# Kernel tuning notes

Measured on AMD Instinct MI355X. Metric: run time of the kernel, lower is better.

## Reference

```python
import jax
import jax.numpy as jnp
from jax import lax
import numpy as np

D_MODEL = 1024
BATCH = 16
SEQ = 256
DEPTH = 2
DEC_BATCH = 2
DEC_SEQ = 4096
PAST_LEN = 512

GRID_W = 64
Q_BLOCK = 128
ROPE_THETA = 10000.0
EPS = 1e-6

GQA_HEADS = 8
GQA_KV_HEADS = 2
GQA_REP = GQA_HEADS // GQA_KV_HEADS
GQA_HEAD_DIM = 64
GQA_WIDTH = GQA_HEADS * GQA_HEAD_DIM
GQA_KV_WIDTH = GQA_KV_HEADS * GQA_HEAD_DIM
GLA_HEADS = 4
GLA_DK = 64
GLA_DV = 128
GLA_WIDTH = GLA_HEADS * GLA_DV
GLA_K_WIDTH = GLA_HEADS * GLA_DK
GLA_RANK = 16
GLA_NORMALIZER = 16.0
GLA_CHUNK = 64
MLA_HEADS = 4
MLA_Q_LORA = 256
MLA_KV_LORA = 256
MLA_NOPE_DIM = 64
MLA_ROPE_DIM = 32
MLA_V_DIM = 128
MLA_WIDTH = MLA_HEADS * MLA_V_DIM

IN_SPLITS = (GQA_WIDTH, GQA_KV_WIDTH, GQA_KV_WIDTH, GQA_WIDTH,
             GLA_K_WIDTH, GLA_K_WIDTH, GLA_WIDTH, GLA_WIDTH, GLA_RANK, GLA_RANK,
             MLA_Q_LORA, MLA_KV_LORA, MLA_ROPE_DIM, MLA_WIDTH,
             D_MODEL, D_MODEL, D_MODEL)
N_IN = sum(IN_SPLITS)


def rms_norm(x, g):
    xf = x.astype(jnp.float32)
    y = xf * lax.rsqrt(jnp.mean(xf * xf, axis=-1, keepdims=True) + EPS)
    return (y * g.astype(jnp.float32)).astype(x.dtype)


def rope_1d(x, pos):
    half = x.shape[-1] // 2
    freqs = ROPE_THETA ** (-jnp.arange(half, dtype=jnp.float32) / half)
    ang = pos[:, None] * freqs
    ang = ang.reshape((1, ang.shape[0]) + (1,) * (x.ndim - 3) + (half,))
    cos, sin = jnp.cos(ang), jnp.sin(ang)
    xf = x.astype(jnp.float32)
    x1, x2 = xf[..., :half], xf[..., half:]
    return jnp.concatenate([x1 * cos - x2 * sin, x1 * sin + x2 * cos], axis=-1).astype(x.dtype)


def axial_rope(x, row, col):
    h = x.shape[-1] // 2
    return jnp.concatenate([rope_1d(x[..., :h], row), rope_1d(x[..., h:], col)], axis=-1)


def block_attention(q, k, v):
    b, nq, g, r, dq = q.shape
    dv = v.shape[-1]
    scale = dq ** -0.5
    qb = q.reshape(b, nq // Q_BLOCK, Q_BLOCK, g, r, dq).swapaxes(0, 1)

    def one_block(qi):
        s = jnp.einsum('bqgrd,bkgd->bgrqk', qi, k).astype(jnp.float32) * scale
        p = jax.nn.softmax(s, axis=-1).astype(v.dtype)
        return jnp.einsum('bgrqk,bkgv->bqgrv', p, v)

    o = lax.map(one_block, qb)
    return o.swapaxes(0, 1).reshape(b, nq, g * r, dv)


def gla_chunked(q, k, v, log_a, s0):
    b, n, h, dk = q.shape
    dv = v.shape[-1]
    nc = n // GLA_CHUNK

    def chunks(t):
        return t.astype(jnp.float32).reshape((b, nc, GLA_CHUNK) + t.shape[2:]).swapaxes(0, 1)

    mask = jnp.tril(jnp.ones((GLA_CHUNK, GLA_CHUNK), dtype=bool))[None, :, :, None, None]

    def step(s, inp):
        qc, kc, vc, gc = inp
        cum = jnp.cumsum(gc, axis=1)
        last = cum[:, -1]
        o_inter = jnp.einsum('bchk,bhkv->bchv', qc * jnp.exp(cum), s)
        decay = jnp.exp(jnp.where(mask, cum[:, :, None] - cum[:, None, :], -jnp.inf))
        att = jnp.einsum('bihk,bjhk,bijhk->bhij', qc, kc, decay)
        o_intra = jnp.einsum('bhij,bjhv->bihv', att, vc)
        s_new = jnp.exp(last)[..., None] * s + jnp.einsum(
            'bjhk,bjhv->bhkv', kc * jnp.exp(last[:, None] - cum), vc)
        return s_new, o_inter + o_intra

    s_fin, o = lax.scan(step, s0.astype(jnp.float32), (chunks(q), chunks(k), chunks(v), chunks(log_a)))
    return o.swapaxes(0, 1).reshape(b, n, h, dv), s_fin


def gla_bidirectional(q, k, v, la_f, la_b, s0_f, s0_b):
    flip = lambda t: jnp.flip(t, axis=1)
    o_f, s_f = gla_chunked(q, k, v, la_f, s0_f)
    o_b, s_b = gla_chunked(flip(q), flip(k), flip(v), flip(la_b), s0_b)
    return o_f + flip(o_b), s_f, s_b


def modulation(cond, w, b):
    m = (jax.nn.silu(cond) @ w + b)[..., None, :]
    return jnp.split(m, 3, axis=-1)


def mixer(h, p, pos, cache):
    bsz, n, _ = h.shape
    z = h @ p['w_in']
    offs = [int(i) for i in np.cumsum(IN_SPLITS)[:-1]]
    (qa, ka, va, ga, qg, kg, vg, gg, rf, rb,
     qlat, kvlat, kr, gc, m1, m2, m3) = jnp.split(z, offs, axis=-1)
    is_ctx = cache is None

    qa = rms_norm(qa.reshape(bsz, n, GQA_KV_HEADS, GQA_REP, GQA_HEAD_DIM), p['g_q_norm'])
    ka = rms_norm(ka.reshape(bsz, n, GQA_KV_HEADS, GQA_HEAD_DIM), p['g_k_norm'])
    va = va.reshape(bsz, n, GQA_KV_HEADS, GQA_HEAD_DIM)
    if is_ctx:
        k_all, v_all = ka, va
    else:
        row, col = pos
        qa = axial_rope(qa, row, col)
        k_all = jnp.concatenate([cache['gqa_k'].astype(h.dtype), axial_rope(ka, row, col)], axis=1)
        v_all = jnp.concatenate([cache['gqa_v'].astype(h.dtype), va], axis=1)
    y_a = block_attention(qa, k_all, v_all).reshape(bsz, n, GQA_WIDTH)
    y_a = (y_a * jax.nn.silu(ga)) @ p['w_o_gqa']

    qg = qg.reshape(bsz, n, GLA_HEADS, GLA_DK) * (GLA_DK ** -0.5)
    kg = kg.reshape(bsz, n, GLA_HEADS, GLA_DK)
    vg = vg.reshape(bsz, n, GLA_HEADS, GLA_DV)
    la_f = jax.nn.log_sigmoid((rf @ p['w_gla_decay_fwd'] + p['b_gla_decay_fwd']).astype(jnp.float32))
    la_b = jax.nn.log_sigmoid((rb @ p['w_gla_decay_bwd'] + p['b_gla_decay_bwd']).astype(jnp.float32))
    la_f = la_f.reshape(bsz, n, GLA_HEADS, GLA_DK) / GLA_NORMALIZER
    la_b = la_b.reshape(bsz, n, GLA_HEADS, GLA_DK) / GLA_NORMALIZER
    if is_ctx:
        s0_f = jnp.zeros((bsz, GLA_HEADS, GLA_DK, GLA_DV), jnp.float32)
        s0_b = s0_f
    else:
        s0_f, s0_b = cache['gla_fwd'], cache['gla_bwd']
    o_g, s_f, s_b = gla_bidirectional(qg, kg, vg, la_f, la_b, s0_f, s0_b)
    o_g = rms_norm(o_g.astype(h.dtype), p['g_gla_out']).reshape(bsz, n, GLA_WIDTH)
    y_b = (o_g * jax.nn.silu(gg)) @ p['w_o_gla']

    cq = (rms_norm(qlat, p['g_mla_q']) @ p['w_mla_uq']).reshape(bsz, n, MLA_HEADS, MLA_NOPE_DIM + MLA_ROPE_DIM)
    q_nope, q_rope = cq[..., :MLA_NOPE_DIM], cq[..., MLA_NOPE_DIM:]
    ckv = rms_norm(kvlat, p['g_mla_kv'])
    if is_ctx:
        ckv_all, kr_all = ckv, kr
    else:
        q_rope = axial_rope(q_rope, row, col)
        kr_lat = axial_rope(kr[:, :, None, :], row, col)[:, :, 0]
        ckv_all = jnp.concatenate([cache['mla_ckv'].astype(h.dtype), ckv], axis=1)
        kr_all = jnp.concatenate([cache['mla_krope'].astype(h.dtype), kr_lat], axis=1)
    nk = ckv_all.shape[1]
    kv = (ckv_all @ p['w_mla_ukv']).reshape(bsz, nk, MLA_HEADS, MLA_NOPE_DIM + MLA_V_DIM)
    k_nope, v_c = kv[..., :MLA_NOPE_DIM], kv[..., MLA_NOPE_DIM:]
    k_c = jnp.concatenate(
        [k_nope, jnp.broadcast_to(kr_all[:, :, None, :], (bsz, nk, MLA_HEADS, MLA_ROPE_DIM))], axis=-1)
    q_c = jnp.concatenate([q_nope, q_rope], axis=-1)[:, :, :, None, :]
    y_c = block_attention(q_c, k_c, v_c).reshape(bsz, n, MLA_WIDTH)
    y_c = (y_c * jax.nn.silu(gc)) @ p['w_o_mla']

    merged = jax.nn.sigmoid(m1) * y_a + jax.nn.sigmoid(m2) * y_b + jax.nn.sigmoid(m3) * y_c
    out = merged @ p['w_out']
    ctx_tensors = (ka, va, ckv, kr, s_f, s_b) if is_ctx else None
    return out, ctx_tensors


def setup_inputs(seed: int = 0) -> dict:
    key = jax.random.key(seed)
    keys = iter(jax.random.split(key, 40))
    L, D = DEPTH, D_MODEL

    def nrm(shape, scale):
        return jax.random.normal(next(keys), shape, jnp.float32) * scale

    return {
        'x_prompt': nrm((BATCH, SEQ, D), 1.0),
        'x_sample': nrm((DEC_BATCH, DEC_SEQ, D), 1.0),
        'cache_gqa_k': nrm((DEC_BATCH, DEPTH, PAST_LEN, GQA_KV_HEADS, GQA_HEAD_DIM), 1.0),
        'cache_gqa_v': nrm((DEC_BATCH, DEPTH, PAST_LEN, GQA_KV_HEADS, GQA_HEAD_DIM), 1.0),
        'cache_mla_ckv': nrm((DEC_BATCH, DEPTH, PAST_LEN, MLA_KV_LORA), 1.0),
        'cache_mla_krope': nrm((DEC_BATCH, DEPTH, PAST_LEN, MLA_ROPE_DIM), 1.0),
        'state_gla_fwd': nrm((DEC_BATCH, DEPTH, GLA_HEADS, GLA_DK, GLA_DV), 0.5),
        'state_gla_bwd': nrm((DEC_BATCH, DEPTH, GLA_HEADS, GLA_DK, GLA_DV), 0.5),
        'c': nrm((DEC_BATCH, D), 1.0),
        'c_ctx': nrm((D,), 1.0),
        'w_mod': nrm((L, D, 3 * D), 0.5 * D ** -0.5),
        'b_mod': nrm((L, 3 * D), 0.02),
        'g_pre': 1.0 + nrm((L, D), 0.02),
        'g_post': 1.0 + nrm((L, D), 0.02),
        'w_in': nrm((L, D, N_IN), D ** -0.5),
        'g_q_norm': 1.0 + nrm((L, GQA_HEAD_DIM), 0.02),
        'g_k_norm': 1.0 + nrm((L, GQA_HEAD_DIM), 0.02),
        'w_gla_decay_fwd': nrm((L, GLA_RANK, GLA_K_WIDTH), GLA_RANK ** -0.5),
        'b_gla_decay_fwd': nrm((L, GLA_K_WIDTH), 0.1),
        'w_gla_decay_bwd': nrm((L, GLA_RANK, GLA_K_WIDTH), GLA_RANK ** -0.5),
        'b_gla_decay_bwd': nrm((L, GLA_K_WIDTH), 0.1),
        'g_gla_out': 1.0 + nrm((L, GLA_DV), 0.02),
        'g_mla_q': 1.0 + nrm((L, MLA_Q_LORA), 0.02),
        'g_mla_kv': 1.0 + nrm((L, MLA_KV_LORA), 0.02),
        'w_mla_uq': nrm((L, MLA_Q_LORA, MLA_HEADS * (MLA_NOPE_DIM + MLA_ROPE_DIM)), MLA_Q_LORA ** -0.5),
        'w_mla_ukv': nrm((L, MLA_KV_LORA, MLA_HEADS * (MLA_NOPE_DIM + MLA_V_DIM)), MLA_KV_LORA ** -0.5),
        'w_o_gqa': nrm((L, GQA_WIDTH, D), GQA_WIDTH ** -0.5),
        'w_o_gla': nrm((L, GLA_WIDTH, D), GLA_WIDTH ** -0.5),
        'w_o_mla': nrm((L, MLA_WIDTH, D), MLA_WIDTH ** -0.5),
        'w_out': nrm((L, D, D), D ** -0.5),
    }

# ... rest of the reference not shown
```

## Files before the change

### kernel.hip

```cpp
#include <hip/hip_runtime.h>
#include <hip/hip_cooperative_groups.h>
#include <cstdio>
namespace cg = cooperative_groups;

typedef unsigned short bfr;
typedef __attribute__((ext_vector_type(8))) short bf16x8;
typedef __attribute__((ext_vector_type(4))) float f32x4;
typedef __attribute__((ext_vector_type(4))) unsigned u32x4;
typedef __attribute__((ext_vector_type(2))) unsigned u32x2;

#define NROWS 12288
#define NCTX 4096
#define ZLD 6976
#define LDT 72
#define SMEM_SHORTS (4 * 128 * LDT)

#define C_QA 0
#define C_KA 512
#define C_VA 640
#define C_GA 768
#define C_QG 1280
#define C_KG 1536
#define C_VG 1792
#define C_GG 2304
// ... 167 lines not shown
                                        const bfr* __restrict__ Q, long ldq, int qmax, int K,
                                        f32x4 (&acc)[4][4], bfr* sm) {
  const int tid = TIDX, lane = tid & 63, wid = tid >> 6;
  const int wr = wid >> 1, wc = wid & 1;
  const int l15 = lane & 15, g = lane >> 4;
  const bfr* pp[2];
  const bfr* qp[2];
  {
    const int r0 = tid >> 2;
    const int c = (tid & 3) ^ ((tid >> 4) & 3);
#pragma unroll
    for (int i = 0; i < 2; i++) {
      int r = r0 + 64 * i;
      pp[i] = P + (long)min(r, pmax - 1) * ldp + c * 8;
      qp[i] = Q + (long)min(r, qmax - 1) * ldq + c * 8;
    }
  }
  const int nk = K >> 5;
#define GEMM_ISSUE(T)                                                    \
  do {                                                                   \
    bfr* nb_ = sm + ((T) & 3) * 8192;                                    \
    glds16(pp[0] + (T) * 32, nb_ + tid * 8);                             \
    glds16(pp[1] + (T) * 32, nb_ + 2048 + tid * 8);                      \
    glds16(qp[0] + (T) * 32, nb_ + 4096 + tid * 8);                      \
    glds16(qp[1] + (T) * 32, nb_ + 6144 + tid * 8);                      \
  } while (0)
  GEMM_ISSUE(0);
  GEMM_ISSUE(1);
  GEMM_ISSUE(2);
  const int pos = (g ^ ((l15 >> 2) & 3)) * 8;
  for (int kt = 0; kt < nk; kt++) {
    if (kt + 2 < nk) asm volatile("s_waitcnt vmcnt(8)" ::: "memory");
    else if (kt + 1 < nk) asm volatile("s_waitcnt vmcnt(4)" ::: "memory");
    else asm volatile("s_waitcnt vmcnt(0)" ::: "memory");
    __builtin_amdgcn_s_barrier();
    if (kt + 3 < nk) GEMM_ISSUE(kt + 3);
    const bfr* Ps = sm + (kt & 3) * 8192;
    const bfr* Qs = Ps + 4096;
    bf16x8 pf[4], qf[4];
#pragma unroll
    for (int m = 0; m < 4; m++) {
      pf[m] = *(const bf16x8*)(Ps + (wr * 64 + m * 16 + l15) * 32 + pos);
      qf[m] = *(const bf16x8*)(Qs + (wc * 64 + m * 16 + l15) * 32 + pos);
    }
#pragma unroll
    for (int m = 0; m < 4; m++)
#pragma unroll
      for (int n = 0; n < 4; n++) acc[m][n] = mfma16(pf[m], qf[n], acc[m][n]);
  }
#undef GEMM_ISSUE
  __syncthreads();
}

__device__ __forceinline__ void gemm256x128(const bfr* __restrict__ P, long ldp, int pmax,
                                            const bfr* __restrict__ Q, long ldq, int K,
                                            f32x4 (&acc)[8][4], bfr* sm, int mode = 0) {
  const int tid = TIDX, lane = tid & 63, wid = tid >> 6;
  const int wr = wid >> 1, wc = wid & 1;
  const int l15 = lane & 15, g = lane >> 4;
  const bfr* pp[4];
  const bfr* qp[2];
  {
    const int r0 = tid >> 2;
    const int c = (tid & 3) ^ (((tid >> 5) & 1) * 3);
#pragma unroll
    for (int i = 0; i < 4; i++) pp[i] = P + (long)min(r0 + 64 * i, pmax - 1) * ldp + c * 8;
#pragma unroll
    for (int i = 0; i < 2; i++) qp[i] = Q + (long)(r0 + 64 * i) * ldq + c * 8;
  }
  const int nk = K >> 5;
#define GEMMW_ISSUE(T)                                                   \
  do {                                                                   \
    bfr* nb_ = sm + ((T) % 3) * 12288;                                   \
    glds16(pp[0] + (T) * 32, nb_ + tid * 8);                             \
    glds16(pp[1] + (T) * 32, nb_ + 2048 + tid * 8);                      \
    glds16(pp[2] + (T) * 32, nb_ + 4096 + tid * 8);                      \
    glds16(pp[3] + (T) * 32, nb_ + 6144 + tid * 8);                      \
    glds16(qp[0] + (T) * 32, nb_ + 8192 + tid * 8);                      \
    glds16(qp[1] + (T) * 32, nb_ + 10240 + tid * 8);                     \
  } while (0)
  GEMMW_ISSUE(0);
  GEMMW_ISSUE(1);
  const int pos = (g ^ (((l15 >> 3) & 1) * 3)) * 8;
  int st = 0;
  for (int kt = 0; kt < nk; kt++) {
    if (kt + 1 < nk) asm volatile("s_waitcnt vmcnt(6)" ::: "memory");
    else asm volatile("s_waitcnt vmcnt(0)" ::: "memory");
    __builtin_amdgcn_s_barrier();
    if (kt + 2 < nk && mode != 1) GEMMW_ISSUE(kt + 2);
    const bfr* Ps = sm + st * 12288;
    const bfr* Qs = Ps + 8192;
    st = (st == 2) ? 0 : st + 1;
    if (mode == 2) continue;
    bf16x8 qf[4];
#pragma unroll
    for (int n = 0; n < 4; n++) qf[n] = *(const bf16x8*)(Qs + (wc * 64 + n * 16 + l15) * 32 + pos);
#pragma unroll
    for (int m = 0; m < 8; m++) {
      bf16x8 pf = *(const bf16x8*)(Ps + (wr * 128 + m * 16 + l15) * 32 + pos);
#pragma unroll
      for (int n = 0; n < 4; n++) acc[m][n] = mfma16(pf, qf[n], acc[m][n]);
    }
  }
#undef GEMMW_ISSUE
  __syncthreads();
}

__device__ __forceinline__ void phase_s0(const Params& p, bfr* sm) {
  const int tid = TIDX;
  float* rope = (float*)(p.ws + WS_ROPE);
  for (int idx = blockIdx.x * 256 + tid; idx < 1536; idx += gridDim.x * 256) {
    if (idx < 1024) {
      int pos = idx >> 4, i = idx & 15;
      float fr = powf(10000.f, -(float)i / 16.f);
      float a = (float)pos * fr;
      rope[idx] = cosf(a);
      rope[1024 + idx] = sinf(a);
    } else {
      int j = idx - 1024;
      int pos = j >> 3, i = j & 7;
      float fr = powf(10000.f, -(float)i / 8.f);
      float a = (float)pos * fr;
      rope[2048 + j] = cosf(a);
      rope[2560 + j] = sinf(a);
    }
  }
  float* smf = (float*)sm;
  float* modp = (float*)(p.ws + WS_MODP);
  for (int it = blockIdx.x; it < 768; it += gridDim.x) {
    int l = it / 384, rem = it % 384, cgp = rem >> 3, ks = rem & 7;
    int col = cgp * 64 + (tid & 63), kq = tid >> 6;
    const float* w = p.in[10] + (long)l * 1024 * 3072 + col;
    float a0 = 0.f, a1 = 0.f, a2 = 0.f;
    int k0 = ks * 128 + kq * 32;
#pragma unroll 8
    for (int k = k0; k < k0 + 32; k++) {
      float wv = w[(long)k * 3072];
      a0 += siluf(p.in[9][k]) * wv;
      a1 += siluf(p.in[8][k]) * wv;
      a2 += siluf(p.in[8][1024 + k]) * wv;
    }
    smf[(kq * 3 + 0) * 64 + (tid & 63)] = a0;
    smf[(kq * 3 + 1) * 64 + (tid & 63)] = a1;
    smf[(kq * 3 + 2) * 64 + (tid & 63)] = a2;
    __syncthreads();
    if (tid < 192) {
      int c = tid >> 6, cc = tid & 63;
      float s = smf[(0 * 3 + c) * 64 + cc] + smf[(1 * 3 + c) * 64 + cc] + smf[(2 * 3 + c) * 64 + cc] + smf[(3 * 3 + c) * 64 + cc];
      modp[((ks * 2 + l) * 3 + c) * 3072 + cgp * 64 + cc] = s;
    }
    __syncthreads();
  }
}

__device__ __forceinline__ void phase_s1(const Params& p) {
// ... 80 lines not shown
      float4 sc = *(const float4*)(md + 1024 + n);
      float h0 = v[i].x * rs * g.x * (1.f + sc.x) + sh.x;
      float h1 = v[i].y * rs * g.y * (1.f + sc.y) + sh.y;
      float h2 = v[i].z * rs * g.z * (1.f + sc.z) + sh.z;
      float h3 = v[i].w * rs * g.w * (1.f + sc.w) + sh.w;
      u32x2 o;
      o.x = pack2(h0, h1);
      o.y = pack2(h2, h3);
      *(u32x2*)(H + (long)row * 1024 + n) = o;
    }
  }
}

__device__ __forceinline__ unsigned xcc_id() { return (unsigned)__builtin_amdgcn_s_getreg((3 << 11) | 20) & 7u; }
template <class CountF>
__device__ __forceinline__ int xq_take(unsigned* ctr, int& q, int& tried, unsigned first, CountF cnt) {
  unsigned j = first;
  for (;;) {
    if (j < (unsigned)cnt(q)) return (q << 20) | (int)j;
    q = (q + 1) & 7;
    if (++tried >= 8) return -1;
    j = atomicAdd(ctr + q * 16, 1u);
  }
}

__device__ __forceinline__ void phase_inproj(const Params& p, int l, bfr* sm, int* s_item, int slot) {
  const bfr* H = (const bfr*)(p.ws + WS_R1);
  const bfr* W = (const bfr*)(p.ws + WS_WIN);
  bfr* Z = (bfr*)(p.ws + WS_Z);
  const int tid = TIDX;
  const int lane = tid & 63, wid = tid >> 6, wr = wid >> 1, wc = wid & 1;
  unsigned* ctr = (unsigned*)(p.ws + WS_CTR) + slot * 128;
  auto cnt = [](int q) { return 96 * ((28 * (q + 1)) / 8 - (28 * q) / 8); };
  int q = (int)xcc_id(), tried = 0;
  unsigned nxt = 0;
  if (tid == 0) nxt = atomicAdd(ctr + q * 16, 1u);
  for (;;) {
    if (tid == 0) *s_item = xq_take(ctr, q, tried, nxt, cnt);
    __syncthreads();
    const int it = *s_item;
    __syncthreads();
    if (it < 0) break;
    const int qq = it >> 20, j = it & 0xfffff;
    if (tid == 0) nxt = atomicAdd(ctr + q * 16, 1u);
    const int tn0 = (28 * qq) / 8, w = (28 * (qq + 1)) / 8 - tn0;
    const int tm = j / w, tn = tn0 + j % w;
    f32x4 acc[8][4];
#pragma unroll
    for (int a = 0; a < 8; a++)
#pragma unroll
      for (int b = 0; b < 4; b++) acc[a][b] = (f32x4){0.f, 0.f, 0.f, 0.f};
#ifdef PROBE_GMODE
    { int mode = (slot >= 6) ? PROBE_GMODE : 0; asm volatile("" : "+s"(mode));
      gemm256x128(W + (long)tn * 256 * 1024, 1024, ZLD - tn * 256, H + (long)tm * 128 * 1024, 1024, 1024, acc, sm, mode); }
#else
    gemm256x128(W + (long)tn * 256 * 1024, 1024, ZLD - tn * 256, H + (long)tm * 128 * 1024, 1024, 1024, acc, sm);
#endif
    {
      const int g = lane >> 4, l15 = lane & 15;
#pragma unroll
      for (int pi = 0; pi < 8; pi++)
#pragma unroll
        for (int qi = 0; qi < 4; qi++) {
          u32x2 o;
          o.x = pack2(acc[pi][qi][0], acc[pi][qi][1]);
          o.y = pack2(acc[pi][qi][2], acc[pi][qi][3]);
          *(u32x2*)(sm + (wc * 64 + qi * 16 + l15) * 264 + wr * 128 + pi * 16 + g * 4) = o;
        }
      __syncthreads();
      const int ncol = min(32, (ZLD - tn * 256) >> 3);
#pragma unroll
      for (int i = 0; i < 16; i++) {
        int c = tid + 256 * i;
        int row = c >> 5, c16 = c & 31;
        if (c16 < ncol)
          *(u32x4*)(Z + (long)(tm * 128 + row) * ZLD + tn * 256 + c16 * 8) = *(const u32x4*)(sm + row * 264 + c16 * 8);
      }
      __syncthreads();
    }
  }
}

__device__ __forceinline__ void unpack8(u32x4 v, float* x) {
  x[0] = lo16(v.x); x[1] = hi16(v.x); x[2] = lo16(v.y); x[3] = hi16(v.y);
  x[4] = lo16(v.z); x[5] = hi16(v.z); x[6] = lo16(v.w); x[7] = hi16(v.w);
}
__device__ __forceinline__ u32x4 pack8(const float* y) {
  u32x4 o;
  o.x = pack2(y[0], y[1]); o.y = pack2(y[2], y[3]); o.z = pack2(y[4], y[5]); o.w = pack2(y[6], y[7]);
  return o;
}

__device__ __forceinline__ void phase_rowpost(const Params& p, int l) {
  const int lane = TIDX & 63;
  bfr* Z = (bfr*)(p.ws + WS_Z);
  const float* rope = (const float*)(p.ws + WS_ROPE);
  bfr* VTA = (bfr*)(p.ws + WS_VTA);
  bfr* KCA = (bfr*)(p.ws + WS_KCA);
  bfr* CKVC = (bfr*)(p.ws + WS_CKVC);
  bfr* KRC = (bfr*)(p.ws + WS_KRC);
  float* out = p.out;
  for (int row = blockIdx.x * 4 + (TIDX >> 6); row < NROWS + 1024; row += gridDim.x * 4) {
    if (row < NROWS) {
      const bool lat = row >= NCTX;
      const int bc = row >> 8, tc = row & 255;
      const int bl = (row - NCTX) >> 12, tl = (row - NCTX) & 4095;
// ... 566 lines not shown
      long ldq;
      long kbase, vbase;
      int nk, key0;
      if (tm < 32) {
        Q = Z + (long)tm * 128 * ZLD + C_KV;
        ldq = ZLD;
        int s = tm >> 1;
        key0 = (tm & 1) * 128;
        nk = 256;
        kbase = (long)s * (4 * 256 * 64);
        vbase = (long)s * 131072;
      } else {
        int r = (tm - 32) * 128;
        int b = r / 4608, within = r % 4608;
        key0 = within;
        nk = 4608;
        kbase = 16l * (4 * 256 * 64) + (long)b * (4 * 4608 * 64);
        vbase = 16l * 131072 + (long)b * (4 * 128 * 4608);
        if (within < 512) {
          Q = (const bfr*)(p.ws + WS_CKVC) + (long)(b * 512 + within) * 256;
          ldq = 256;
        } else {
          Q = Z + (long)(NCTX + b * 4096 + within - 512) * ZLD + C_KV;
          ldq = ZLD;
        }
      }
      gemm128((const bfr*)(p.ws + WS_WUKV) + (long)tn * 128 * 256, 256, 128, Q, ldq, 128, 256, acc, sm);
      bfr* KN = (bfr*)(p.ws + WS_KNOPE);
      bfr* VTC = (bfr*)(p.ws + WS_VTC);
#pragma unroll
      for (int pi = 0; pi < 4; pi++) {
        int n0 = tn * 128 + wr * 64 + pi * 16 + g * 4;
        int head = n0 / 192, w = n0 % 192;
#pragma unroll
        for (int qi = 0; qi < 4; qi++) {
          int key = key0 + wc * 64 + qi * 16 + (lane & 15);
          if (w < 64) {
            u32x2 o;
            o.x = pack2(acc[pi][qi][0], acc[pi][qi][1]);
            o.y = pack2(acc[pi][qi][2], acc[pi][qi][3]);
            *(u32x2*)(KN + kbase + ((long)head * nk + key) * 64 + w) = o;
          } else {
#pragma unroll
            for (int r = 0; r < 4; r++)
              VTC[vbase + ((long)head * 128 + (w - 64) + r) * nk + key] = f2bf(acc[pi][qi][r]);
          }
        }
      }
    }
  }
}

template <int DQ, int DV, bool MLA>
__device__ __forceinline__ void attn_item(const Params& p, int seq, int head, int qblk, bfr* sm, int dry) {
  constexpr int KLD = DQ + 8;
  constexpr int KSZ = 64 * KLD;
  constexpr int VSZ = DV * LDT;
  constexpr int BUF = KSZ + VSZ;
  constexpr int NKK = DQ / 32;
  constexpr int NDV = DV / 16;
  constexpr int NVL = DV / 32;
  const int tid = TIDX, lane = tid & 63, wid = tid >> 6, g = lane >> 4, l15 = lane & 15;
  bfr* Z = (bfr*)(p.ws + WS_Z);
  const bool lat = seq >= 16;
  const int b = seq - 16;
  const int nk = lat ? 4608 : 256;
  const int rowbase = lat ? NCTX + b * 4096 : seq * 256;
  const int nkt = nk >> 6;

  bf16x8 qf[2][NKK];
#pragma unroll
  for (int qb = 0; qb < 2; qb++) {
    int qrow = rowbase + qblk * 128 + wid * 32 + qb * 16 + l15;
    const bfr* qp = MLA ? ((const bfr*)(p.ws + WS_CQ) + (long)qrow * 384 + head * 96) : (Z + (long)qrow * ZLD + C_QA + head * 64);
#pragma unroll
    for (int kk = 0; kk < NKK; kk++) qf[qb][kk] = *(const bf16x8*)(qp + kk * 32 + g * 8);
  }

  u32x4 rk[2], rkr, rv[NVL];
  auto prefetch = [&](int kt) {
    int k0 = kt * 64;
    bool cache = lat && (k0 < 512);
    int tokrow0 = lat ? (NCTX + b * 4096 + k0 - 512) : (seq * 256 + k0);
    if (!MLA) {
      int kvh = head >> 2;
#pragma unroll
      for (int i = 0; i < 2; i++) {
        int c = tid + 256 * i;
        int kr_ = c >> 3, ch = c & 7;
        const bfr* src = cache ? ((const bfr*)(p.ws + WS_KCA) + (long)(b * 512 + k0 + kr_) * 128 + kvh * 64 + ch * 8)
                               : (Z + (long)(tokrow0 + kr_) * ZLD + C_KA + kvh * 64 + ch * 8);
        rk[i] = *(const u32x4*)src;
      }
      long vb = lat ? (16l * 32768 + (long)b * (2 * 64 * 4608)) : ((long)seq * 32768);
#pragma unroll
      for (int i = 0; i < NVL; i++) {
        int c = tid + 256 * i;
        int dv = c >> 3, ch = c & 7;
        rv[i] = *(const u32x4*)((const bfr*)(p.ws + WS_VTA) + vb + (long)(kvh * 64 + dv) * nk + k0 + ch * 8);
      }
    } else {
      long kb = lat ? (16l * (4 * 256 * 64) + (long)b * (4 * 4608 * 64)) : ((long)seq * (4 * 256 * 64));
#pragma unroll
      for (int i = 0; i < 2; i++) {
        int c = tid + 256 * i;
        int kr_ = c >> 3, ch = c & 7;
        rk[i] = *(const u32x4*)((const bfr*)(p.ws + WS_KNOPE) + kb + ((long)head * nk + k0 + kr_) * 64 + ch * 8);
      }
      {
        int kr_ = tid >> 2, ch = tid & 3;
        const bfr* src = cache ? ((const bfr*)(p.ws + WS_KRC) + (long)(b * 512 + k0 + kr_) * 32 + ch * 8)
                               : (Z + (long)(tokrow0 + kr_) * ZLD + C_KR + ch * 8);
        rkr = *(const u32x4*)src;
      }
      long vb = lat ? (16l * 131072 + (long)b * (4 * 128 * 4608)) : ((long)seq * 131072);
#pragma unroll
      for (int i = 0; i < NVL; i++) {
        int c = tid + 256 * i;
        int dv = c >> 3, ch = c & 7;
        rv[i] = *(const u32x4*)((const bfr*)(p.ws + WS_VTC) + vb + (long)(head * 128 + dv) * nk + k0 + ch * 8);
      }
    }
  };

  f32x4 o[2][NDV];
#pragma unroll
  for (int qb = 0; qb < 2; qb++)
#pragma unroll
    for (int d = 0; d < NDV; d++) o[qb][d] = (f32x4){0.f, 0.f, 0.f, 0.f};
  float mrun[2] = {0.f, 0.f};
  f32x4 lacc[2] = {(f32x4){0.f, 0.f, 0.f, 0.f}, (f32x4){0.f, 0.f, 0.f, 0.f}};
  const bf16x8 ones = (bf16x8){(short)0x3F80, (short)0x3F80, (short)0x3F80, (short)0x3F80, (short)0x3F80, (short)0x3F80, (short)0x3F80, (short)0x3F80};

  prefetch(0);
  for (int kt = 0; kt < nkt; kt++) {
    bfr* Ks = sm + (kt & 1) * BUF;
    bfr* Vs = Ks + KSZ;
#pragma unroll
    for (int i = 0; i < 2; i++) {
      int c = tid + 256 * i;
      *(u32x4*)(Ks + (c >> 3) * KLD + (c & 7) * 8) = rk[i];
    }
    if (MLA) *(u32x4*)(Ks + (tid >> 2) * KLD + 64 + (tid & 3) * 8) = rkr;
#pragma unroll
    for (int i = 0; i < NVL; i++) {
      int c = tid + 256 * i;
      *(u32x4*)(Vs + (c >> 3) * LDT + (c & 7) * 8) = rv[i];
    }
    __syncthreads();
    if (kt + 1 < nkt) prefetch(kt + 1);

    f32x4 s[2][4];
#pragma unroll
    for (int t = 0; t < 4; t++) {
      s[0][t] = (f32x4){-mrun[0], -mrun[0], -mrun[0], -mrun[0]};
      s[1][t] = (f32x4){-mrun[1], -mrun[1], -mrun[1], -mrun[1]};
      int krow = 32 * (t >> 1) + 8 * (l15 >> 2) + 4 * (t & 1) + (l15 & 3);
#pragma unroll
      for (int kk = 0; kk < NKK; kk++) {
        bf16x8 kf = *(const bf16x8*)(Ks + krow * KLD + kk * 32 + g * 8);
        s[0][t] = mfma16(kf, qf[0][kk], s[0][t]);
        s[1][t] = mfma16(kf, qf[1][kk], s[1][t]);
      }
    }
    bf16x8 pf[2][2];
#pragma unroll
    for (int qb = 0; qb < 2; qb++) {
      float mt = s[qb][0][0];
#pragma unroll
      for (int t = 0; t < 4; t++)
#pragma unroll
        for (int r = 0; r < 4; r++) mt = fmaxf(mt, s[qb][t][r]);
      mt = fmaxf(mt, __shfl_xor(mt, 16));
      mt = fmaxf(mt, __shfl_xor(mt, 32));
      const bool need = mt > 8.f;
      if (__builtin_amdgcn_ballot_w64(need) != 0ull) {
        const float dm = need ? mt : 0.f;
        const float alpha = __builtin_amdgcn_exp2f(-dm);
        mrun[qb] += dm;
        lacc[qb] *= alpha;
#pragma unroll
        for (int d = 0; d < NDV; d++) o[qb][d] *= alpha;
#pragma unroll
        for (int t = 0; t < 4; t++) s[qb][t] -= dm;
      }
#pragma unroll
      for (int t = 0; t < 4; t++)
#pragma unroll
        for (int r = 0; r < 4; r++) s[qb][t][r] = __builtin_amdgcn_exp2f(s[qb][t][r]);
#pragma unroll
      for (int sx = 0; sx < 2; sx++) {
        u32x4 u;
        u.x = pack2(s[qb][2 * sx][0], s[qb][2 * sx][1]);
        u.y = pack2(s[qb][2 * sx][2], s[qb][2 * sx][3]);
        u.z = pack2(s[qb][2 * sx + 1][0], s[qb][2 * sx + 1][1]);
        u.w = pack2(s[qb][2 * sx + 1][2], s[qb][2 * sx + 1][3]);
        pf[qb][sx] = *(bf16x8*)&u;
      }
    }
#pragma unroll
    for (int d = 0; d < NDV; d++) {
#pragma unroll
      for (int sx = 0; sx < 2; sx++) {
        bf16x8 vf = *(const bf16x8*)(Vs + (d * 16 + l15) * LDT + sx * 32 + g * 8);
        o[0][d] = mfma16(vf, pf[0][sx], o[0][d]);
        o[1][d] = mfma16(vf, pf[1][sx], o[1][d]);
      }
    }
#pragma unroll
    for (int sx = 0; sx < 2; sx++) {
      lacc[0] = mfma16(ones, pf[0][sx], lacc[0]);
      lacc[1] = mfma16(ones, pf[1][sx], lacc[1]);
    }
  }
  __syncthreads();
#pragma unroll
  for (int qb = 0; qb < 2; qb++) {
    float inv = 1.f / lacc[qb][0];
    int qrow = rowbase + qblk * 128 + wid * 32 + qb * 16 + l15;
    bfr* gp = Z + (long)qrow * ZLD + (MLA ? C_GC : C_GA) + head * DV + g * 4;
#pragma unroll
    for (int d = 0; d < NDV; d++) {
      u32x2 gr = *(const u32x2*)(gp + d * 16);
      float y0 = o[qb][d][0] * inv * siluf(lo16(gr.x));
      float y1 = o[qb][d][1] * inv * siluf(hi16(gr.x));
      float y2 = o[qb][d][2] * inv * siluf(lo16(gr.y));
      float y3 = o[qb][d][3] * inv * siluf(hi16(gr.y));
      u32x2 ov;
      ov.x = pack2(y0, y1);
      ov.y = pack2(y2, y3);
      if (!dry) *(u32x2*)(gp + d * 16) = ov;
    }
  }
}

__device__ __forceinline__ void phase_mixers(const Params& p, int l, bfr* sm, int* s_item, int dry) {
  unsigned* ctr = (unsigned*)(p.ws + WS_CTR) + (2 + l + 2 * dry) * 128;
  auto cnt = [](int) { return 180; };
  int q = (int)xcc_id(), tried = 0;
  for (;;) {
    if (TIDX == 0) {
      unsigned first = atomicAdd(ctr + q * 16, 1u);
      *s_item = xq_take(ctr, q, tried, first, cnt);
    }
    __syncthreads();
    const int it = *s_item;
    __syncthreads();
    if (it < 0) break;
    const int x = it >> 20, j = it & 0xfffff;
    int kind, a0, a1, a2, a3 = 0;
    if (j < 4) {
      int idx = x * 4 + j;
      kind = 3; a0 = idx >> 4; a1 = (idx >> 2) & 3; a2 = (idx >> 1) & 1; a3 = idx & 1;
    } else if (j < 36) {
      kind = 1; a0 = 16 + (x >> 2); a1 = x & 3; a2 = j - 4;
    } else if (j < 100) {
      int i = j - 36;
      kind = 2; a0 = 16 + (x >> 2); a1 = ((x >> 1) & 1) * 4 + (x & 1) * 2 + (i >> 5); a2 = i & 31;
    } else if (j < 132) {
      int i = j - 100;
      kind = 0; a0 = 2 * x + (i >> 4); a1 = (i >> 2) & 3; a2 = (i >> 1) & 1; a3 = i & 1;
    } else if (j < 148) {
      int i = j - 132;
      kind = 1; a0 = 2 * x + (i >> 3); a1 = (i >> 1) & 3; a2 = i & 1;
    } else {
      int i = j - 148;
      kind = 2; a0 = 2 * x + (i >> 4); a1 = (i >> 1) & 7; a2 = i & 1;
    }
#ifdef PROBE_MIXKIND
    if (dry && ((PROBE_MIXKIND == 1) != (kind == 0 || kind == 3))) continue;
#endif
    if (kind == 0) gla_item<64>(p, l, a0, a1, a2, a3, sm);
    else if (kind == 3) gla_chain_item(p, l, a0, a1, a2, a3, sm);
    else if (kind == 1) attn_item<96, 128, true>(p, a0, a1, a2, sm, dry);
    else attn_item<64, 64, false>(p, a0, a1, a2, sm, dry);
  }
}

__device__ __forceinline__ void phase_gla_out(const Params& p, int l) {
  const int lane = TIDX & 63;
  bfr* Z = (bfr*)(p.ws + WS_Z);
  const bfr* OF = (const bfr*)(p.ws + WS_R1);
  const bfr* OB = OF + (long)NROWS * 512;
  for (int row = blockIdx.x * 4 + (TIDX >> 6); row < NROWS; row += gridDim.x * 4) {
    float a[8], c[8], gt[8];
    unpack8(*(const u32x4*)(OF + (long)row * 512 + lane * 8), a);
    unpack8(*(const u32x4*)(OB + (long)row * 512 + lane * 8), c);
    bfr* gp = Z + (long)row * ZLD + C_GG + lane * 8;
    unpack8(*(const u32x4*)gp, gt);
    float ss = 0.f;
#pragma unroll
    for (int e = 0; e < 8; e++) {
      a[e] = bf2f(f2bf(a[e] + c[e]));
      ss += a[e] * a[e];
    }
    ss += __shfl_xor(ss, 1); ss += __shfl_xor(ss, 2); ss += __shfl_xor(ss, 4); ss += __shfl_xor(ss, 8);
    float rs = rsqrtf(ss * (1.f / 128.f) + 1e-6f);
    const float* gg = p.in[21] + l * 128 + (lane & 15) * 8;
#pragma unroll
    for (int e = 0; e < 8; e++) a[e] = a[e] * rs * gg[e] * siluf(gt[e]);
    *(u32x4*)gp = pack8(a);
  }
}

__device__ __forceinline__ void phase_merge(const Params& p, bfr* sm) {
  bfr* Z = (bfr*)(p.ws + WS_Z);
  bfr* MG = (bfr*)(p.ws + WS_R1);
  const int lane = TIDX & 63, wid = TIDX >> 6, wr = wid >> 1, wc = wid & 1, g = lane >> 4;
  for (int t = blockIdx.x; t < 96 * 8; t += gridDim.x) {
    int tn = t & 7, tm = t >> 3;
    f32x4 totl[4][4];
#pragma unroll
    for (int a = 0; a < 4; a++)
#pragma unroll
      for (int b = 0; b < 4; b++) totl[a][b] = (f32x4){0.f, 0.f, 0.f, 0.f};
#pragma unroll 1
    for (int seg = 0; seg < 3; seg++) {
      f32x4 acc[4][4];
#pragma unroll
      for (int a = 0; a < 4; a++)
#pragma unroll
        for (int b = 0; b < 4; b++) acc[a][b] = (f32x4){0.f, 0.f, 0.f, 0.f};
      int ycol = seg == 0 ? C_GA : (seg == 1 ? C_GG : C_GC);
      int mcol = C_M1 + seg * 1024;
      const bfr* W = (const bfr*)(p.ws + WS_WOA + (unsigned long)seg * 1048576ul) + (long)tn * 128 * 512;
      gemm128(W, 512, 128, Z + (long)tm * 128 * ZLD + ycol, ZLD, 128, 512, acc, sm);
#pragma unroll
      for (int pi = 0; pi < 4; pi++) {
        int n0 = tn * 128 + wr * 64 + pi * 16 + g * 4;
#pragma unroll
        for (int qi = 0; qi < 4; qi++) {
          int tok = tm * 128 + wc * 64 + qi * 16 + (lane & 15);
          u32x2 mr = *(const u32x2*)(Z + (long)tok * ZLD + mcol + n0);
          totl[pi][qi][0] += sigmf(lo16(mr.x)) * acc[pi][qi][0];
          totl[pi][qi][1] += sigmf(hi16(mr.x)) * acc[pi][qi][1];
          totl[pi][qi][2] += sigmf(lo16(mr.y)) * acc[pi][qi][2];
          totl[pi][qi][3] += sigmf(hi16(mr.y)) * acc[pi][qi][3];
        }
      }
    }
#pragma unroll
    for (int pi = 0; pi < 4; pi++) {
      int n0 = tn * 128 + wr * 64 + pi * 16 + g * 4;
#pragma unroll
      for (int qi = 0; qi < 4; qi++) {
        int tok = tm * 128 + wc * 64 + qi * 16 + (lane & 15);
        u32x2 o;
        o.x = pack2(totl[pi][qi][0], totl[pi][qi][1]);
        o.y = pack2(totl[pi][qi][2], totl[pi][qi][3]);
        *(u32x2*)(MG + (long)tok * 1024 + n0) = o;
      }
    }
  }
}

__device__ __forceinline__ void phase_outproj(const Params& p, bfr* sm) {
  const bfr* MG = (const bfr*)(p.ws + WS_R1);
  float* OUT = (float*)(p.ws + WS_Z);
  const int lane = TIDX & 63, wid = TIDX >> 6, wr = wid >> 1, wc = wid & 1, g = lane >> 4;
  for (int t = blockIdx.x; t < 96 * 8; t += gridDim.x) {
    int tn = t & 7, tm = t >> 3;
    f32x4 acc[4][4];
#pragma unroll
    for (int a = 0; a < 4; a++)
#pragma unroll
      for (int b = 0; b < 4; b++) acc[a][b] = (f32x4){0.f, 0.f, 0.f, 0.f};
    gemm128((const bfr*)(p.ws + WS_WOUT) + (long)tn * 128 * 1024, 1024, 128, MG + (long)tm * 128 * 1024, 1024, 128, 1024, acc,
            sm);
#pragma unroll
    for (int pi = 0; pi < 4; pi++) {
      int n0 = tn * 128 + wr * 64 + pi * 16 + g * 4;
#pragma unroll
      for (int qi = 0; qi < 4; qi++) {
        int tok = tm * 128 + wc * 64 + qi * 16 + (lane & 15);
        *(float4*)(OUT + (long)tok * 1024 + n0) = make_float4(acc[pi][qi][0], acc[pi][qi][1], acc[pi][qi][2], acc[pi][qi][3]);
      }
    }
  }
}

__device__ __forceinline__ void phase_post(const Params& p, int l) {
  const int lane = TIDX & 63;
  const float* mod = (const float*)(p.ws + WS_MOD);
  const float* OUT = (const float*)(p.ws + WS_Z);
  bfr* H = (bfr*)(p.ws + WS_R1);
  for (int row = blockIdx.x * 4 + (TIDX >> 6); row < NROWS; row += gridDim.x * 4) {
    const float* x = (l == 0) ? xrow(p, row) : (p.out + (long)row * 1024);
    const float* md = mod + (l * 3 + row_cond(row)) * 3072;
    float4 v[4];
    float ss = 0.f;
#pragma unroll
    for (int i = 0; i < 4; i++) {
      v[i] = *(const float4*)(OUT + (long)row * 1024 + i * 256 + lane * 4);
      ss += v[i].x * v[i].x + v[i].y * v[i].y + v[i].z * v[i].z + v[i].w * v[i].w;
    }
    ss = wave_sum(ss);
    float rs = rsqrtf(ss * (1.f / 1024.f) + 1e-6f);
    float ss2 = 0.f;
#pragma unroll
    for (int i = 0; i < 4; i++) {
      int n = i * 256 + lane * 4;
      float4 g = *(const float4*)(p.in[13] + l * 1024 + n);
      float4 gt = *(const float4*)(md + 2048 + n);
      float4 xv = *(const float4*)(x + n);
      v[i].x = xv.x + gt.x * (v[i].x * rs * g.x);
      v[i].y = xv.y + gt.y * (v[i].y * rs * g.y);
      v[i].z = xv.z + gt.z * (v[i].z * rs * g.z);
      v[i].w = xv.w + gt.w * (v[i].w * rs * g.w);
      *(float4*)(p.out + (long)row * 1024 + n) = v[i];
      ss2 += v[i].x * v[i].x + v[i].y * v[i].y + v[i].z * v[i].z + v[i].w * v[i].w;
    }
    if (l == 0) {
      ss2 = wave_sum(ss2);
      float rs2 = rsqrtf(ss2 * (1.f / 1024.f) + 1e-6f);
      const float* md1 = mod + (1 * 3 + row_cond(row)) * 3072;
#pragma unroll
      for (int i = 0; i < 4; i++) {
        int n = i * 256 + lane * 4;
        float4 g = *(const float4*)(p.in[12] + 1024 + n);
        float4 sh = *(const float4*)(md1 + n);
        float4 sc = *(const float4*)(md1 + 1024 + n);
        float h0 = v[i].x * rs2 * g.x * (1.f + sc.x) + sh.x;
        float h1 = v[i].y * rs2 * g.y * (1.f + sc.y) + sh.y;
        float h2 = v[i].z * rs2 * g.z * (1.f + sc.z) + sh.z;
        float h3 = v[i].w * rs2 * g.w * (1.f + sc.w) + sh.w;
        u32x2 o;
        o.x = pack2(h0, h1);
        o.y = pack2(h2, h3);
        *(u32x2*)(H + (long)row * 1024 + n) = o;
      }
    }
  }
}

__global__ void __launch_bounds__(256, 2) fwd_megakernel(Params p) {
  __shared__ __attribute__((aligned(16))) bfr sm[SMEM_SHORTS + 16];
  int* s_item_p = (int*)(sm + SMEM_SHORTS + 8);
  cg::grid_group grid = cg::this_grid();
  if (threadIdx.x == 0) { ((unsigned*)(sm + SMEM_SHORTS))[0] = 0u; ((unsigned*)(sm + SMEM_SHORTS))[1] = 0u; }
  __syncthreads();
  XcdBarrier xb = xcd_barrier_post((unsigned*)(p.ws + WS_BAR), (volatile LAS unsigned*)(sm + SMEM_SHORTS));
  if (p.ws == nullptr) grid.sync();
#ifdef PROBE_SYNC
#define GSYNC do { xcd_barrier(xb); xcd_barrier(xb); } while (0)
#else
#define GSYNC xcd_barrier(xb)
#endif
#ifdef PROBE_PRE
  phase_s0(launder(p), sm);
  GSYNC;
  phase_s1(launder(p));
  wconv_phase(p, 0, sm);
  GSYNC;
  phase_prenorm0(launder(p));
  GSYNC;
#endif

#ifndef PH
#define PH 0xffff
#endif
#if PH & 1
  phase_s0(launder(p), sm);
#endif
  GSYNC;
#if PH & 2
  phase_s1(launder(p));
  wconv_phase(p, 0, sm);
#endif
  GSYNC;
#if PH & 4
  phase_prenorm0(launder(p));
#endif
  GSYNC;
  for (int l = 0; l < 2; l++) {
#if PH & 8
#ifdef PROBE_INPROJ
    phase_inproj(launder(p), l, sm, s_item_p, 6 + l);
    GSYNC;
#endif
    phase_inproj(launder(p), l, sm, s_item_p, l);
#endif
    GSYNC;
#if PH & 16
    phase_rowpost(launder(p), l);
#endif
    GSYNC;
#if PH & 32
#ifdef PROBE_MLAUP
    phase_mla_up(launder(p), l, sm);
    GSYNC;
#endif
    phase_mla_up(launder(p), l, sm);
#endif
    GSYNC;
#if PH & 64
#ifdef PROBE_MIX
    { int dry = 1; asm volatile("" : "+s"(dry)); phase_mixers(launder(p), l, sm, s_item_p, dry); }
    GSYNC;
#endif
// ... 53 lines not shown
```

Before: 1.683 ms.

## Split merge/outproj tail tiles, add 4-stage gemm, schedule MFMA interleave, defer softmax shuffles

Merge and output projection now run over 1024 work items: the first 512 keep 128-token tiles and the last rows are split into 64-token half tiles. This balances the final wave of work across blocks, and a new templated 4-stage-prefetch gemm128q serves both tile sizes. The wide 256x128 GEMM now loads all P fragments first and uses sched_group_barrier hints to interleave MFMAs with LDS reads. The attention online-softmax skips the cross-lane max shuffles unless some lane already exceeds the threshold. The barrier object is rebuilt at each sync. Extra probe modes are added behind ifdefs. The trade-off is more, smaller tiles with extra fixed overhead per item, and a GEMM schedule that may or may not suit the compiler.

Result: faster. 1.617 ms (-3.9%).

```diff
diff --git a/kernel.hip b/kernel.hip
--- a/kernel.hip
+++ b/kernel.hip
@@ -243,6 +243,61 @@
   __syncthreads();
 }
 
+template <int NQ>
+__device__ __forceinline__ void gemm128q(const bfr* __restrict__ P, long ldp, const bfr* __restrict__ Q, long ldq, int K,
+                                         f32x4 (&acc)[4][NQ], bfr* sm) {
+  constexpr int QI = NQ / 2;
+  constexpr int STG = 4096 + QI * 2048;
+  const int tid = TIDX, lane = tid & 63, wid = tid >> 6;
+  const int wr = wid >> 1, wc = wid & 1;
+  const int l15 = lane & 15, g = lane >> 4;
+  const bfr* pp[2];
+  const bfr* qp[QI];
+  {
+    const int r0 = tid >> 2;
+    const int c = (tid & 3) ^ (((tid >> 5) & 1) * 3);
+#pragma unroll
+    for (int i = 0; i < 2; i++) pp[i] = P + (long)(r0 + 64 * i) * ldp + c * 8;
+#pragma unroll
+    for (int i = 0; i < QI; i++) qp[i] = Q + (long)(r0 + 64 * i) * ldq + c * 8;
+  }
+  const int nk = K >> 5;
+  auto issue = [&](int T) {
+    bfr* nb_ = sm + (T & 3) * STG;
+    glds16(pp[0] + T * 32, nb_ + tid * 8);
+    glds16(pp[1] + T * 32, nb_ + 2048 + tid * 8);
+#pragma unroll
+    for (int i = 0; i < QI; i++) glds16(qp[i] + T * 32, nb_ + 4096 + i * 2048 + tid * 8);
+  };
+  issue(0);
+  issue(1);
+  issue(2);
+  const int pos = (g ^ (((l15 >> 3) & 1) * 3)) * 8;
+  for (int kt = 0; kt < nk; kt++) {
+    if (kt + 2 < nk) {
+      if (QI == 2) asm volatile("s_waitcnt vmcnt(8)" ::: "memory"); else asm volatile("s_waitcnt vmcnt(6)" ::: "memory");
+    } else if (kt + 1 < nk) {
+      if (QI == 2) asm volatile("s_waitcnt vmcnt(4)" ::: "memory"); else asm volatile("s_waitcnt vmcnt(3)" ::: "memory");
+    } else {
+      asm volatile("s_waitcnt vmcnt(0)" ::: "memory");
+    }
+    __builtin_amdgcn_s_barrier();
+    if (kt + 3 < nk) issue(kt + 3);
+    const bfr* Ps = sm + (kt & 3) * STG;
+    const bfr* Qs = Ps + 4096;
+    bf16x8 pf[4], qf[NQ];
+#pragma unroll
+    for (int m = 0; m < 4; m++) pf[m] = *(const bf16x8*)(Ps + (wr * 64 + m * 16 + l15) * 32 + pos);
+#pragma unroll
+    for (int n = 0; n < NQ; n++) qf[n] = *(const bf16x8*)(Qs + (wc * 16 * NQ + n * 16 + l15) * 32 + pos);
+#pragma unroll
+    for (int m = 0; m < 4; m++)
+#pragma unroll
+      for (int n = 0; n < NQ; n++) acc[m][n] = mfma16(pf[m], qf[n], acc[m][n]);
+  }
+  __syncthreads();
+}
+
 __device__ __forceinline__ void gemm256x128(const bfr* __restrict__ P, long ldp, int pmax,
                                             const bfr* __restrict__ Q, long ldq, int K,
                                             f32x4 (&acc)[8][4], bfr* sm, int mode = 0) {
@@ -282,16 +337,22 @@
     const bfr* Ps = sm + st * 12288;
     const bfr* Qs = Ps + 8192;
     st = (st == 2) ? 0 : st + 1;
-    if (mode == 2) continue;
-    bf16x8 qf[4];
+    bf16x8 qf[4], pf[8];
 #pragma unroll
     for (int n = 0; n < 4; n++) qf[n] = *(const bf16x8*)(Qs + (wc * 64 + n * 16 + l15) * 32 + pos);
 #pragma unroll
-    for (int m = 0; m < 8; m++) {
-      bf16x8 pf = *(const bf16x8*)(Ps + (wr * 128 + m * 16 + l15) * 32 + pos);
-#pragma unroll
-      for (int n = 0; n < 4; n++) acc[m][n] = mfma16(pf, qf[n], acc[m][n]);
-    }
+    for (int m = 0; m < 8; m++) pf[m] = *(const bf16x8*)(Ps + (wr * 128 + m * 16 + l15) * 32 + pos);
+#pragma unroll
+    for (int m = 0; m < 8; m++)
+#pragma unroll
+      for (int n = 0; n < 4; n++) acc[m][n] = mfma16(pf[m], qf[n], acc[m][n]);
+    __builtin_amdgcn_sched_group_barrier(0x100, 6, 0);
+#pragma unroll
+    for (int i = 0; i < 6; i++) {
+      __builtin_amdgcn_sched_group_barrier(0x008, 4, 0);
+      __builtin_amdgcn_sched_group_barrier(0x100, 1, 0);
+    }
+    __builtin_amdgcn_sched_group_barrier(0x008, 8, 0);
   }
 #undef GEMMW_ISSUE
   __syncthreads();
@@ -478,6 +539,9 @@
       for (int b = 0; b < 4; b++) acc[a][b] = (f32x4){0.f, 0.f, 0.f, 0.f};
 #ifdef PROBE_GMODE
     { int mode = (slot >= 6) ? PROBE_GMODE : 0; asm volatile("" : "+s"(mode));
+#ifdef PROBE_DEGEN
+      if (slot >= 6) gemm256x128(W, 1024, 256, H, 1024, 1024, acc, sm, mode); else
+#endif
       gemm256x128(W + (long)tn * 256 * 1024, 1024, ZLD - tn * 256, H + (long)tm * 128 * 1024, 1024, 1024, acc, sm, mode); }
 #else
     gemm256x128(W + (long)tn * 256 * 1024, 1024, ZLD - tn * 256, H + (long)tm * 128 * 1024, 1024, 1024, acc, sm);
@@ -1150,7 +1214,7 @@
 }
 
 template <int DQ, int DV, bool MLA>
-__device__ __forceinline__ void attn_item(const Params& p, int seq, int head, int qblk, bfr* sm, int dry) {
+__device__ __forceinline__ void attn_item(const Params& p, int seq, int head, int qblk, bfr* sm, int dry, int amode = 0) {
   constexpr int KLD = DQ + 8;
   constexpr int KSZ = 64 * KLD;
   constexpr int VSZ = DV * LDT;
@@ -1234,6 +1298,7 @@
   for (int kt = 0; kt < nkt; kt++) {
     bfr* Ks = sm + (kt & 1) * BUF;
     bfr* Vs = Ks + KSZ;
+    if (amode != 1) {
 #pragma unroll
     for (int i = 0; i < 2; i++) {
       int c = tid + 256 * i;
@@ -1245,8 +1310,10 @@
       int c = tid + 256 * i;
       *(u32x4*)(Vs + (c >> 3) * LDT + (c & 7) * 8) = rv[i];
     }
+    }
     __syncthreads();
-    if (kt + 1 < nkt) prefetch(kt + 1);
+    if (kt + 1 < nkt && amode != 1) prefetch(kt + 1);
+    if (amode == 2) continue;
 
     f32x4 s[2][4];
 #pragma unroll
@@ -1269,10 +1336,10 @@
       for (int t = 0; t < 4; t++)
 #pragma unroll
         for (int r = 0; r < 4; r++) mt = fmaxf(mt, s[qb][t][r]);
-      mt = fmaxf(mt, __shfl_xor(mt, 16));
-      mt = fmaxf(mt, __shfl_xor(mt, 32));
-      const bool need = mt > 8.f;
-      if (__builtin_amdgcn_ballot_w64(need) != 0ull) {
+      if (__builtin_amdgcn_ballot_w64(mt > 8.f) != 0ull) {
+        mt = fmaxf(mt, __shfl_xor(mt, 16));
+        mt = fmaxf(mt, __shfl_xor(mt, 32));
+        const bool need = mt > 8.f;
         const float dm = need ? mt : 0.f;
         const float alpha = __builtin_amdgcn_exp2f(-dm);
         mrun[qb] += dm;
@@ -1370,8 +1437,13 @@
 #endif
     if (kind == 0) gla_item<64>(p, l, a0, a1, a2, a3, sm);
     else if (kind == 3) gla_chain_item(p, l, a0, a1, a2, a3, sm);
+#ifdef PROBE_AMODE
+    else if (kind == 1) { int am = dry ? PROBE_AMODE : 0; attn_item<96, 128, true>(p, a0, a1, a2, sm, dry, am); }
+    else { int am = dry ? PROBE_AMODE : 0; attn_item<64, 64, false>(p, a0, a1, a2, sm, dry, am); }
+#else
     else if (kind == 1) attn_item<96, 128, true>(p, a0, a1, a2, sm, dry);
     else attn_item<64, 64, false>(p, a0, a1, a2, sm, dry);
+#endif
   }
 }
 
@@ -1401,78 +1473,96 @@
   }
 }
 
-__device__ __forceinline__ void phase_merge(const Params& p, bfr* sm) {
+template <int NQ>
+__device__ __forceinline__ void merge_tile(const Params& p, bfr* sm, int tn, int tok0) {
   bfr* Z = (bfr*)(p.ws + WS_Z);
   bfr* MG = (bfr*)(p.ws + WS_R1);
   const int lane = TIDX & 63, wid = TIDX >> 6, wr = wid >> 1, wc = wid & 1, g = lane >> 4;
-  for (int t = blockIdx.x; t < 96 * 8; t += gridDim.x) {
-    int tn = t & 7, tm = t >> 3;
-    f32x4 totl[4][4];
+  f32x4 totl[4][NQ];
+#pragma unroll
+  for (int a = 0; a < 4; a++)
+#pragma unroll
+    for (int b = 0; b < NQ; b++) totl[a][b] = (f32x4){0.f, 0.f, 0.f, 0.f};
+#pragma unroll 1
+  for (int seg = 0; seg < 3; seg++) {
+    f32x4 acc[4][NQ];
 #pragma unroll
     for (int a = 0; a < 4; a++)
 #pragma unroll
-      for (int b = 0; b < 4; b++) totl[a][b] = (f32x4){0.f, 0.f, 0.f, 0.f};
-#pragma unroll 1
-    for (int seg = 0; seg < 3; seg++) {
-      f32x4 acc[4][4];
-#pragma unroll
-      for (int a = 0; a < 4; a++)
-#pragma unroll
-        for (int b = 0; b < 4; b++) acc[a][b] = (f32x4){0.f, 0.f, 0.f, 0.f};
-      int ycol = seg == 0 ? C_GA : (seg == 1 ? C_GG : C_GC);
-      int mcol = C_M1 + seg * 1024;
-      const bfr* W = (const bfr*)(p.ws + WS_WOA + (unsigned long)seg * 1048576ul) + (long)tn * 128 * 512;
-      gemm128(W, 512, 128, Z + (long)tm * 128 * ZLD + ycol, ZLD, 128, 512, acc, sm);
-#pragma unroll
-      for (int pi = 0; pi < 4; pi++) {
-        int n0 = tn * 128 + wr * 64 + pi * 16 + g * 4;
-#pragma unroll
-        for (int qi = 0; qi < 4; qi++) {
-          int tok = tm * 128 + wc * 64 + qi * 16 + (lane & 15);
-          u32x2 mr = *(const u32x2*)(Z + (long)tok * ZLD + mcol + n0);
-          totl[pi][qi][0] += sigmf(lo16(mr.x)) * acc[pi][qi][0];
-          totl[pi][qi][1] += sigmf(hi16(mr.x)) * acc[pi][qi][1];
-          totl[pi][qi][2] += sigmf(lo16(mr.y)) * acc[pi][qi][2];
-          totl[pi][qi][3] += sigmf(hi16(mr.y)) * acc[pi][qi][3];
-        }
-      }
-    }
+      for (int b = 0; b < NQ; b++) acc[a][b] = (f32x4){0.f, 0.f, 0.f, 0.f};
+    int ycol = seg == 0 ? C_GA : (seg == 1 ? C_GG : C_GC);
+    int mcol = C_M1 + seg * 1024;
+    const bfr* W = (const bfr*)(p.ws + WS_WOA + (unsigned long)seg * 1048576ul) + (long)tn * 128 * 512;
+    gemm128q<NQ>(W, 512, Z + (long)tok0 * ZLD + ycol, ZLD, 512, acc, sm);
 #pragma unroll
     for (int pi = 0; pi < 4; pi++) {
       int n0 = tn * 128 + wr * 64 + pi * 16 + g * 4;
 #pragma unroll
-      for (int qi = 0; qi < 4; qi++) {
-        int tok = tm * 128 + wc * 64 + qi * 16 + (lane & 15);
-        u32x2 o;
-        o.x = pack2(totl[pi][qi][0], totl[pi][qi][1]);
-        o.y = pack2(totl[pi][qi][2], totl[pi][qi][3]);
-        *(u32x2*)(MG + (long)tok * 1024 + n0) = o;
-      }
-    }
-  }
-}
-
-__device__ __forceinline__ void phase_outproj(const Params& p, bfr* sm) {
+      for (int qi = 0; qi < NQ; qi++) {
+        int tok = tok0 + wc * 16 * NQ + qi * 16 + (lane & 15);
+        u32x2 mr = *(const u32x2*)(Z + (long)tok * ZLD + mcol + n0);
+        totl[pi][qi][0] += sigmf(lo16(mr.x)) * acc[pi][qi][0];
+        totl[pi][qi][1] += sigmf(hi16(mr.x)) * acc[pi][qi][1];
+        totl[pi][qi][2] += sigmf(lo16(mr.y)) * acc[pi][qi][2];
+        totl[pi][qi][3] += sigmf(hi16(mr.y)) * acc[pi][qi][3];
+      }
+    }
+  }
+#pragma unroll
+  for (int pi = 0; pi < 4; pi++) {
+    int n0 = tn * 128 + wr * 64 + pi * 16 + g * 4;
+#pragma unroll
+    for (int qi = 0; qi < NQ; qi++) {
+      int tok = tok0 + wc * 16 * NQ + qi * 16 + (lane & 15);
+      u32x2 o;
+      o.x = pack2(totl[pi][qi][0], totl[pi][qi][1]);
+      o.y = pack2(totl[pi][qi][2], totl[pi][qi][3]);
+      *(u32x2*)(MG + (long)tok * 1024 + n0) = o;
+    }
+  }
+}
+
+__device__ __forceinline__ void phase_merge(const Params& p, bfr* sm) {
+  for (int t = blockIdx.x; t < 1024; t += gridDim.x) {
+    if (t < 512) {
+      merge_tile<4>(p, sm, t & 7, (t >> 3) * 128);
+    } else {
+      int u = t - 512;
+      int full = 512 + (u >> 1);
+      merge_tile<2>(p, sm, full & 7, (full >> 3) * 128 + (u & 1) * 64);
+    }
+  }
+}
+
+template <int NQ>
+__device__ __forceinline__ void outproj_tile(const Params& p, bfr* sm, int tn, int tok0) {
   const bfr* MG = (const bfr*)(p.ws + WS_R1);
   float* OUT = (float*)(p.ws + WS_Z);
   const int lane = TIDX & 63, wid = TIDX >> 6, wr = wid >> 1, wc = wid & 1, g = lane >> 4;
-  for (int t = blockIdx.x; t < 96 * 8; t += gridDim.x) {
-    int tn = t & 7, tm = t >> 3;
-    f32x4 acc[4][4];
-#pragma unroll
-    for (int a = 0; a < 4; a++)
-#pragma unroll
-      for (int b = 0; b < 4; b++) acc[a][b] = (f32x4){0.f, 0.f, 0.f, 0.f};
-    gemm128((const bfr*)(p.ws + WS_WOUT) + (long)tn * 128 * 1024, 1024, 128, MG + (long)tm * 128 * 1024, 1024, 128, 1024, acc,
-            sm);
-#pragma unroll
-    for (int pi = 0; pi < 4; pi++) {
-      int n0 = tn * 128 + wr * 64 + pi * 16 + g * 4;
-#pragma unroll
-      for (int qi = 0; qi < 4; qi++) {
-        int tok = tm * 128 + wc * 64 + qi * 16 + (lane & 15);
-        *(float4*)(OUT + (long)tok * 1024 + n0) = make_float4(acc[pi][qi][0], acc[pi][qi][1], acc[pi][qi][2], acc[pi][qi][3]);
-      }
+  f32x4 acc[4][NQ];
+#pragma unroll
+  for (int a = 0; a < 4; a++)
+#pragma unroll
+    for (int b = 0; b < NQ; b++) acc[a][b] = (f32x4){0.f, 0.f, 0.f, 0.f};
+  gemm128q<NQ>((const bfr*)(p.ws + WS_WOUT) + (long)tn * 128 * 1024, 1024, MG + (long)tok0 * 1024, 1024, 1024, acc, sm);
+#pragma unroll
+  for (int pi = 0; pi < 4; pi++) {
+    int n0 = tn * 128 + wr * 64 + pi * 16 + g * 4;
+#pragma unroll
+    for (int qi = 0; qi < NQ; qi++) {
+      int tok = tok0 + wc * 16 * NQ + qi * 16 + (lane & 15);
+      *(float4*)(OUT + (long)tok * 1024 + n0) = make_float4(acc[pi][qi][0], acc[pi][qi][1], acc[pi][qi][2], acc[pi][qi][3]);
+    }
+  }
+}
+__device__ __forceinline__ void phase_outproj(const Params& p, bfr* sm) {
+  for (int t = blockIdx.x; t < 1024; t += gridDim.x) {
+    if (t < 512) {
+      outproj_tile<4>(p, sm, t & 7, (t >> 3) * 128);
+    } else {
+      int u = t - 512;
+      int full = 512 + (u >> 1);
+      outproj_tile<2>(p, sm, full & 7, (full >> 3) * 128 + (u & 1) * 64);
     }
   }
 }
@@ -1539,10 +1629,13 @@
   __syncthreads();
   XcdBarrier xb = xcd_barrier_post((unsigned*)(p.ws + WS_BAR), (volatile LAS unsigned*)(sm + SMEM_SHORTS));
   if (p.ws == nullptr) grid.sync();
+  (void)xb;
+#define GSYNC1 do { XcdBarrier b_; b_.bar = (unsigned*)(p.ws + WS_BAR); b_.x = xb_xcc_id(); \
+                    b_.st = (volatile LAS unsigned*)(sm + SMEM_SHORTS); xcd_barrier(b_); } while (0)
 #ifdef PROBE_SYNC
-#define GSYNC do { xcd_barrier(xb); xcd_barrier(xb); } while (0)
+#define GSYNC do { GSYNC1; GSYNC1; } while (0)
 #else
-#define GSYNC xcd_barrier(xb)
+#define GSYNC GSYNC1
 #endif
 #ifdef PROBE_PRE
   phase_s0(launder(p), sm);
```
